# Kernel tuning notes

Measured on AMD Instinct MI355X. Metric: run time of the kernel, lower is better.

The kernel has to match this reference:

```python
"""Two layers of a hybrid chunk-causal streaming encoder: parallel MLA + forgetting-attention branches, one inference step.

Each layer: h = RMSNorm(x); one combined input projection h @ w_in whose columns are partitioned into
  [MLA q-latent | MLA kv-latent | MLA rotary key | MLA SiLU gate | FoX q | FoX k | FoX v | FoX forget logits | FoX SiLU gate | merge gate A | merge gate B].
Branch A is multi-head latent attention (low-rank q and kv, decoupled rotary key) with the block-causal chunk mask (CHUNK=64).
Branch B is forgetting attention: logits + sum_{s<j<=t} log f_j, mask s <= t, no positional encoding.
Each branch output is multiplied by SiLU of its gate path, projected to D_MODEL, and the two are merged with
per-channel sigmoid gates computed from h. Then one output projection and a residual add. A final RMSNorm follows the stack.

Inputs:
  x_prompt (BATCH, SEQ, D_MODEL), x_sample (DEC_BATCH, DEC_SEQ, D_MODEL)
  cache_mla_ckv   (DEPTH, DEC_BATCH, PAST_LEN, KV_LORA)   normalised kv latent
  cache_mla_krope (DEPTH, DEC_BATCH, PAST_LEN, ROPE_DIM)  rotated decoupled key
  cache_fox_k     (DEPTH, DEC_BATCH, PAST_LEN, FOX_H, FOX_DH)
  cache_fox_v     (DEPTH, DEC_BATCH, PAST_LEN, FOX_H, FOX_DH)
  cache_fox_logf  (DEPTH, DEC_BATCH, PAST_LEN, FOX_H)     per-row log forget values
  weights stacked with leading DEPTH axis, final_g (D_MODEL,)
Output tuple:
  (y_prompt (BATCH,SEQ,D_MODEL), y_sample (DEC_BATCH,DEC_SEQ,D_MODEL),
   p_ckv (DEPTH,BATCH,SEQ,KV_LORA), p_krope (DEPTH,BATCH,SEQ,ROPE_DIM),
   p_fk (DEPTH,BATCH,SEQ,FOX_H,FOX_DH), p_fv (DEPTH,BATCH,SEQ,FOX_H,FOX_DH), p_logf (DEPTH,BATCH,SEQ,FOX_H),
   s_ckv (DEPTH,DEC_BATCH,DEC_SEQ,KV_LORA), s_krope (DEPTH,DEC_BATCH,DEC_SEQ,ROPE_DIM),
   s_fk (DEPTH,DEC_BATCH,DEC_SEQ,FOX_H,FOX_DH), s_fv (DEPTH,DEC_BATCH,DEC_SEQ,FOX_H,FOX_DH), s_logf (DEPTH,DEC_BATCH,DEC_SEQ,FOX_H))
"""
import math
import jax, jax.numpy as jnp
from jax import lax
import numpy as np

D_MODEL = 1024
BATCH = 1
SEQ = 16384
DEPTH = 2
DEC_BATCH = 16
DEC_SEQ = 16
PAST_LEN = 1024

CHUNK = 64
QBLOCK = 128
MLA_H = 8
NOPE_DIM = 64
ROPE_DIM = 32
MLA_DV = 64
Q_LORA = 384
KV_LORA = 256
MLA_W = MLA_H * MLA_DV
MLA_SCALE = 1.0 / math.sqrt(NOPE_DIM + ROPE_DIM)
ROPE_THETA = 10000.0
FOX_H = 8
FOX_DH = 64
FOX_W = FOX_H * FOX_DH
FOX_SCALE = 1.0 / math.sqrt(FOX_DH)
IN_SIZES = (Q_LORA, KV_LORA, ROPE_DIM, MLA_W, FOX_W, FOX_W, FOX_W, FOX_H, FOX_W, D_MODEL, D_MODEL)
IN_WIDTH = Q_LORA + KV_LORA + ROPE_DIM + MLA_W + 4 * FOX_W + FOX_H + 2 * D_MODEL
EPS = 1e-6
NEG = -1e30


def rmsnorm(x, g):
    x32 = x.astype(jnp.float32)
    y = x32 * lax.rsqrt(jnp.mean(x32 * x32, axis=-1, keepdims=True) + EPS)
    return (y * g.astype(jnp.float32)).astype(x.dtype)


def rope(x, pos):
    half = x.shape[-1] // 2
    inv = jnp.exp(-math.log(ROPE_THETA) * jnp.arange(half, dtype=jnp.float32) / half)
    ang = pos.astype(jnp.float32)[:, None] * inv[None, :]
    cos = jnp.cos(ang)[:, None, :].astype(x.dtype)
    sin = jnp.sin(ang)[:, None, :].astype(x.dtype)
    x1, x2 = x[..., :half], x[..., half:]
    return jnp.concatenate([x1 * cos - x2 * sin, x1 * sin + x2 * cos], axis=-1)


def project(h, pos, w_in, g_q, w_uq, g_kv, b_f):
    B, T, _ = h.shape
    z = h @ w_in
    offs = np.cumsum(IN_SIZES)[:-1].tolist()
    z_cq, z_ckv, z_kr, za, fq, fk, fv, zf, zb, ga, gb = jnp.split(z, offs, axis=-1)
    cq = rmsnorm(z_cq, g_q)
    q = (cq @ w_uq).reshape(B, T, MLA_H, NOPE_DIM + ROPE_DIM)
    q = jnp.concatenate([q[..., :NOPE_DIM], rope(q[..., NOPE_DIM:], pos)], axis=-1)
    ckv = rmsnorm(z_ckv, g_kv)
    kr = rope(z_kr[:, :, None, :], pos)[:, :, 0, :]
    fq = fq.reshape(B, T, FOX_H, FOX_DH)
    fk = fk.reshape(B, T, FOX_H, FOX_DH)
    fv = fv.reshape(B, T, FOX_H, FOX_DH)
    logf = jax.nn.log_sigmoid((zf + b_f).astype(jnp.float32))
    return q, ckv, kr, za, fq, fk, fv, logf, zb, ga, gb


def mla_expand(ckv, kr, w_ukv):
    B, L, _ = ckv.shape
    kv = (ckv @ w_ukv).reshape(B, L, MLA_H, NOPE_DIM + MLA_DV)
    k = jnp.concatenate([kv[..., :NOPE_DIM], jnp.broadcast_to(kr[:, :, None, :], (B, L, MLA_H, ROPE_DIM))], axis=-1)
    return k, kv[..., NOPE_DIM:]


def attend(q, k, v, qpos, kpos, scale, chunk_causal, cq=None, ck=None):
    s = jnp.einsum('bqhd,bkhd->bhqk', q, k).astype(jnp.float32) * scale
    if cq is not None:
        s = s + (jnp.transpose(cq, (0, 2, 1))[:, :, :, None] - jnp.transpose(ck, (0, 2, 1))[:, :, None, :])
    if chunk_causal:
        ok = (kpos[None, :] // CHUNK) <= (qpos[:, None] // CHUNK)
    else:
        ok = kpos[None, :] <= qpos[:, None]
    s = jnp.where(ok, s, NEG)
    p = jax.nn.softmax(s, axis=-1).astype(v.dtype)
    return jnp.einsum('bhqk,bkhd->bqhd', p, v)


def blocked_attend(q, k, v, pos, scale, chunk_causal, cum=None):
    B, S, H, D = q.shape
    nb = S // QBLOCK
    qb = q.reshape(B, nb, QBLOCK, H, D).swapaxes(0, 1)
    pb = pos.reshape(nb, QBLOCK)
    if cum is None:
        out = lax.map(lambda a: attend(a[0], k, v, a[1], pos, scale, chunk_causal), (qb, pb))
    else:
        cb = cum.reshape(B, nb, QBLOCK, H).swapaxes(0, 1)
        out = lax.map(lambda a: attend(a[0], k, v, a[1], pos, scale, chunk_causal, a[2], cum), (qb, pb, cb))
    return out.swapaxes(0, 1).reshape(B, S, H, v.shape[-1])


def merge(o_a, za, o_b, zb, ga, gb, w_oa, w_ob, w_out):
    B, T = o_a.shape[:2]
    a = (o_a.reshape(B, T, MLA_W) * jax.nn.silu(za)) @ w_oa
    b = (o_b.reshape(B, T, FOX_W) * jax.nn.silu(zb)) @ w_ob
    return (jax.nn.sigmoid(ga) * a + jax.nn.sigmoid(gb) * b) @ w_out


def setup_inputs(seed: int = 0) -> dict:
    key = jax.random.key(seed)
    ks = jax.random.split(key, 24)
    n = lambda k, s, sc: jax.random.normal(k, s, jnp.float32) * sc
    return {
        "x_prompt": n(ks[0], (BATCH, SEQ, D_MODEL), 1.0),
        "x_sample": n(ks[1], (DEC_BATCH, DEC_SEQ, D_MODEL), 1.0),
        "cache_mla_ckv": n(ks[2], (DEPTH, DEC_BATCH, PAST_LEN, KV_LORA), 1.0),
        "cache_mla_krope": n(ks[3], (DEPTH, DEC_BATCH, PAST_LEN, ROPE_DIM), 1.0),
        "cache_fox_k": n(ks[4], (DEPTH, DEC_BATCH, PAST_LEN, FOX_H, FOX_DH), 1.0),
        "cache_fox_v": n(ks[5], (DEPTH, DEC_BATCH, PAST_LEN, FOX_H, FOX_DH), 1.0),
        "cache_fox_logf": jax.nn.log_sigmoid(2.0 + n(ks[6], (DEPTH, DEC_BATCH, PAST_LEN, FOX_H), 0.5)),
        "norm_g": 1.0 + n(ks[7], (DEPTH, D_MODEL), 0.02),
        "w_in": n(ks[8], (DEPTH, D_MODEL, IN_WIDTH), D_MODEL ** -0.5),
        "g_q": 1.0 + n(ks[9], (DEPTH, Q_LORA), 0.02),
        "w_uq": n(ks[10], (DEPTH, Q_LORA, MLA_H * (NOPE_DIM + ROPE_DIM)), Q_LORA ** -0.5),
        "g_kv": 1.0 + n(ks[11], (DEPTH, KV_LORA), 0.02),
        "w_ukv": n(ks[12], (DEPTH, KV_LORA, MLA_H * (NOPE_DIM + MLA_DV)), KV_LORA ** -0.5),
        "b_f": 2.0 + n(ks[13], (DEPTH, FOX_H), 0.5),
        "w_oa": n(ks[14], (DEPTH, MLA_W, D_MODEL), MLA_W ** -0.5),
        "w_ob": n(ks[15], (DEPTH, FOX_W, D_MODEL), FOX_W ** -0.5),
        "w_out": n(ks[16], (DEPTH, D_MODEL, D_MODEL), D_MODEL ** -0.5),
        "final_g": 1.0 + n(ks[17], (D_MODEL,), 0.02),
    }


def reference(x_prompt, x_sample, cache_mla_ckv, cache_mla_krope, cache_fox_k, cache_fox_v, cache_fox_logf,
              norm_g, w_in, g_q, w_uq, g_kv, w_ukv, b_f, w_oa, w_ob, w_out, final_g):
    S = x_prompt.shape[1]
    T = x_sample.shape[1]
    P = cache_mla_ckv.shape[2]
    pos_p = jnp.arange(S, dtype=jnp.int32)
    pos_s = P + jnp.arange(T, dtype=jnp.int32)
    kpos_s = jnp.arange(P + T, dtype=jnp.int32)
    xp, xs = x_prompt, x_sample
    p_ckv, p_kr, p_fk, p_fv, p_lf = [], [], [], [], []
    s_ckv, s_kr, s_fk, s_fv, s_lf = [], [], [], [], []
    for l in range(DEPTH):
        h = rmsnorm(xp, norm_g[l])
        q, ckv, kr, za, fq, fk, fv, logf, zb, ga, gb = project(h, pos_p, w_in[l], g_q[l], w_uq[l], g_kv[l], b_f[l])
        k_a, v_a = mla_expand(ckv, kr, w_ukv[l])
        o_a = blocked_attend(q, k_a, v_a, pos_p, MLA_SCALE, True)
        cum = jnp.cumsum(logf, axis=1)
        o_b = blocked_attend(fq, fk, fv, pos_p, FOX_SCALE, False, cum)
        xp = xp + merge(o_a, za, o_b, zb, ga, gb, w_oa[l], w_ob[l], w_out[l])
        p_ckv.append(ckv); p_kr.append(kr); p_fk.append(fk); p_fv.append(fv); p_lf.append(logf)

        h = rmsnorm(xs, norm_g[l])
        q, ckv, kr, za, fq, fk, fv, logf, zb, ga, gb = project(h, pos_s, w_in[l], g_q[l], w_uq[l], g_kv[l], b_f[l])
        ckv_all = jnp.concatenate([cache_mla_ckv[l].astype(ckv.dtype), ckv], axis=1)
        kr_all = jnp.concatenate([cache_mla_krope[l].astype(kr.dtype), kr], axis=1)
        k_a, v_a = mla_expand(ckv_all, kr_all, w_ukv[l])
        o_a = attend(q, k_a, v_a, pos_s, kpos_s, MLA_SCALE, True)
        fk_all = jnp.concatenate([cache_fox_k[l].astype(fk.dtype), fk], axis=1)
        fv_all = jnp.concatenate([cache_fox_v[l].astype(fv.dtype), fv], axis=1)
        cum = jnp.cumsum(jnp.concatenate([cache_fox_logf[l].astype(jnp.float32), logf], axis=1), axis=1)
        o_b = attend(fq, fk_all, fv_all, pos_s, kpos_s, FOX_SCALE, False, cum[:, P:], cum)
        xs = xs + merge(o_a, za, o_b, zb, ga, gb, w_oa[l], w_ob[l], w_out[l])
        s_ckv.append(ckv); s_kr.append(kr); s_fk.append(fk); s_fv.append(fv); s_lf.append(logf)

    y_prompt = rmsnorm(xp, final_g)
    y_sample = rmsnorm(xs, final_g)
    return (y_prompt, y_sample,
            jnp.stack(p_ckv), jnp.stack(p_kr), jnp.stack(p_fk), jnp.stack(p_fv), jnp.stack(p_lf),
            jnp.stack(s_ckv), jnp.stack(s_kr), jnp.stack(s_fk), jnp.stack(s_fv), jnp.stack(s_lf))
```

## Files before the change

kernel.hip:

```cpp
#include <hip/hip_runtime.h>
#include <hip/hip_cooperative_groups.h>
#include <cstdio>
#include <cstdint>
namespace cg = cooperative_groups;
namespace pg8 {
#define PG8_LAS __attribute__((address_space(3)))
typedef unsigned short bf16_t;
typedef short bf16x8 __attribute__((ext_vector_type(8)));
typedef float f32x4 __attribute__((ext_vector_type(4)));
typedef unsigned u32x4 __attribute__((ext_vector_type(4)));
constexpr int BM = 256, BK = 64, HALF = 128, HTB = HALF * BK * 2  , STAGE_BYTES = 8 * HTB, NXCD = 8, WGM = 8;

__host__ __device__ __forceinline__ int lds_byte(int r, int c) { const int st = (r >> 4) * 2 + (c >> 5), rr = r & 15, cc = c & 31, ob = rr * 64 + cc * 2; return st * 1024 + (ob ^ (((ob >> 9) & 1) << 5)); }
__host__ __device__ __forceinline__ void stage_rc(int b, int& R, int& C) { const int st = b / 1024, sb = b % 1024, swz = sb ^ (((sb >> 9) & 1) << 5); R = (st >> 1) * 16 + swz / 64; C = (st & 1) * 32 + (swz % 64) / 2; }
__host__ __device__ __forceinline__ int perm32(int rho) { const int n = rho >> 4, i = rho & 15; return 8 * (i >> 2) + 4 * n + (i & 3); }

struct Unit { int pm, pn; };
struct Gemm { const bf16_t* A; const bf16_t* Bt; int M, N, K; };

struct StaticOrder {
    int nM, nN, nwg, G, c;
    __host__ __device__ void init(int M, int N, int G_, int c_) { nM = M / BM; nN = N / BM; nwg = nM * nN; G = G_; c = c_; }
    __host__ __device__ bool next(int i, Unit& u) const {
        const long L = (long)i * G + c; if (L >= nwg) return false;
// ... 75 lines not shown
            PG8_LDA(At, 0, 1); PG8_STAGE(PG8_SB(0, 0), b2, voffB); PG8_STAGE(PG8_SB(0, 1), b2 + hstep, voffB); PG8_STAGE(PG8_SA(0, 0), a2, voffA);
            PG8_WAIT_V(8); PG8_WAIT_L(0); PG8_BAR; PG8_MMA(1, 0, At, B0); PG8_MMA(1, 1, At, B1); PG8_BAR; PG8_SCHED;
            PG8_LDB(B0, 1, 0); PG8_LDB(B1, 1, 1); PG8_SCHED; PG8_LDA(At, 1, 0); PG8_STAGE(PG8_SA(0, 1), a2 + hstep, voffA);
            PG8_WAIT_V(8); PG8_WAIT_L(0); PG8_BAR; PG8_MMA(0, 0, At, B0); PG8_MMA(0, 1, At, B1); PG8_BAR; PG8_SCHED;
            PG8_LDA(At, 1, 1); PG8_STAGE(PG8_SB(1, 0), b3, voffB); PG8_STAGE(PG8_SB(1, 1), b3 + hstep, voffB); PG8_STAGE(PG8_SA(1, 0), a3, voffA);
            PG8_WAIT_V(8); PG8_WAIT_L(0); PG8_BAR; PG8_MMA(1, 0, At, B0); PG8_MMA(1, 1, At, B1); PG8_BAR; PG8_SCHED;
            } else {
            PG8_LDB(B0, 0, 0); PG8_SCHED; PG8_LDA(At, 0, 0); PG8_STAGE(PG8_SA(1, 1), a1 + hstep, voffA);
            PG8_WAIT_L(8); PG8_BAR; PG8_WAIT_L(0); PG8_MMA(0, 0, At, B0); PG8_BAR; PG8_SCHED;
            PG8_LDB(B1, 0, 1); PG8_STAGE(PG8_SB(0, 0), b2, voffB);
            PG8_BAR; PG8_WAIT_L(0); PG8_MMA(0, 1, At, B1); PG8_BAR;
            PG8_LDA(At, 0, 1); PG8_STAGE(PG8_SA(0, 0), a2, voffA);
            PG8_BAR; PG8_WAIT_L(0); PG8_MMA(1, 0, At, B0); PG8_BAR; PG8_SCHED;
            PG8_STAGE(PG8_SB(0, 1), b2 + hstep, voffB);
            PG8_WAIT_V(6); PG8_BAR; PG8_MMA(1, 1, At, B1); PG8_BAR;
            PG8_LDB(B0, 1, 0); PG8_SCHED; PG8_LDA(At, 1, 0); PG8_STAGE(PG8_SA(0, 1), a2 + hstep, voffA);
            PG8_WAIT_L(8); PG8_BAR; PG8_WAIT_L(0); PG8_MMA(0, 0, At, B0); PG8_BAR; PG8_SCHED;
            PG8_LDB(B1, 1, 1); PG8_STAGE(PG8_SB(1, 0), b3, voffB);
            PG8_BAR; PG8_WAIT_L(0); PG8_MMA(0, 1, At, B1); PG8_BAR;
            PG8_LDA(At, 1, 1); PG8_STAGE(PG8_SA(1, 0), a3, voffA);
            PG8_BAR; PG8_WAIT_L(0); PG8_MMA(1, 0, At, B0); PG8_BAR; PG8_SCHED;
            PG8_STAGE(PG8_SB(1, 1), b3 + hstep, voffB);
            PG8_WAIT_V(6); PG8_BAR; PG8_MMA(1, 1, At, B1); PG8_BAR;
            }
        }
        if constexpr (ALIGN_EPI) { if (wr == 0) PG8_BAR; }
        if constexpr (!Epi::AFTER_DRAIN) { E(acc, cur, wr, wc, fr, fq); S.done(cur); }
        if (!has_next) break;
#pragma unroll
        for (int a = 0; a < 2; ++a)
#pragma unroll
            for (int b = 0; b < 2; ++b)
#pragma unroll
                for (int m = 0; m < 4; ++m)
#pragma unroll
                    for (int n = 0; n < 2; ++n) acc[a][b][m][n] = (f32x4){0.f, 0.f, 0.f, 0.f};
        cur = nxt; cA = nA; cB = nB; ++ui;
        if constexpr (ALIGN_EPI) { if (wr == 1) PG8_BAR; }
    }
    PG8_WAIT_V(0);
    if constexpr (!ALIGN_EPI) { if (wr == 0) PG8_BAR; }
    PG8_BAR;
    if constexpr (Epi::AFTER_DRAIN) { E.fused(acc, cur, wr, wc, fr, fq, lds, wid, lane); S.done(cur); }
#undef PG8_SA
#undef PG8_SB
#undef PG8_STAGE
#undef PG8_LDA
#undef PG8_LDB
#undef PG8_MMA
#undef PG8_WAIT_V
#undef PG8_WAIT_L
#undef PG8_BAR
#undef PG8_SCHED
}
}

#ifndef MK_MULTI
#define MK_MULTI 0
#endif
#define LAS __attribute__((address_space(3)))
using pg8::bf16_t; using pg8::bf16x8; using pg8::f32x4; using pg8::u32x4; using pg8::Unit;
typedef float f32x16 __attribute__((ext_vector_type(16)));
typedef float f32x2v __attribute__((ext_vector_type(2)));
typedef unsigned u32x2 __attribute__((ext_vector_type(2)));

constexpr int MP = 16384, MSM = 256, MT = MP + MSM;
constexpr int DM = 1024, NIN = 5376, NINSRC = 5288;
constexpr int PAST = 1024, TKEYS = 1040;
constexpr float LOG2E = 1.4426950408889634f;
constexpr float C2F = 0.125f * LOG2E;
constexpr float C2M = 0.10206207261596577f * LOG2E;
constexpr float EPSN = 1e-6f;
constexpr float NEGB = -1e30f;

constexpr size_t MiB = 1u << 20;
constexpr size_t WS_W = 0;
constexpr size_t W_IN = 0, W_UQ = 11 * MiB, W_UK = 11 * MiB + 768 * 1024, W_UV = 12 * MiB, W_OA = 12 * MiB + 512 * 1024, W_OB = 13 * MiB + 512 * 1024, W_OUT = 14 * MiB + 512 * 1024;
constexpr size_t WS_A1 = 17 * MiB;
constexpr size_t WS_A2 = 50 * MiB;
constexpr size_t WS_SA = 83 * MiB, WS_SB = 99 * MiB + 512 * 1024;
constexpr size_t WS_GA = 116 * MiB, WS_GB = 149 * MiB;
constexpr size_t WS_VTF = 182 * MiB;
constexpr size_t WS_MISC = 198 * MiB + 512 * 1024;
constexpr size_t MI_KR = 0, MI_TAB = MiB + 256 * 1024, MI_LOGF = 3 * MiB + 256 * 1024, MI_CUM2 = 4 * MiB, MI_CUMS = 4 * MiB + 512 * 1024, MI_KMAX = 5 * MiB + 256 * 1024, MI_BAR = 5 * MiB + 320 * 1024, MI_RSQ = 5 * MiB + 336 * 1024, MI_RSK = MI_RSQ + 66560;
constexpr size_t WS_A8 = 204 * MiB;
constexpr size_t A8_QF = 0, A8_KF = 16 * MiB + 256 * 1024, A8_KN = 32 * MiB + 512 * 1024, A8_VTM = 48 * MiB + 512 * 1024;
constexpr size_t WS_CQ = 269 * MiB;
constexpr size_t WS_END = 282 * MiB;

constexpr size_t O_Y = 0, O_PCKV = 17039360, O_PKR = 25427968, O_PFK = 26476544, O_PFV = 43253760, O_PLF = 60030976,
                 O_SCKV = 60293120, O_SKR = 60424192, O_SFK = 60440576, O_SFV = 60702720, O_SLF = 60964864, O_TOTAL = 60968960;

constexpr int LDS_BYTES = 132096;

struct Params { const float* in[18]; float* out; unsigned char* ws; int ph_lo, ph_hi; };

__device__ __forceinline__ float bf2f(unsigned short u) { return __uint_as_float((unsigned)u << 16); }
__device__ __forceinline__ unsigned f2bf(float f) { unsigned u = __builtin_bit_cast(unsigned, f); return (u + 0x7fffu + ((u >> 16) & 1u)) >> 16; }
__device__ __forceinline__ unsigned pk2(float lo, float hi) { return f2bf(lo) | (f2bf(hi) << 16); }
__device__ __forceinline__ float wave_sum(float v) {
#pragma unroll
    for (int o = 1; o < 64; o <<= 1) v += __shfl_xor(v, o);
    return v;
}
__device__ __forceinline__ float wave_max(float v) {
#pragma unroll
    for (int o = 1; o < 64; o <<= 1) v = fmaxf(v, __shfl_xor(v, o));
    return v;
}
__device__ __forceinline__ float sigmoidf_(float x) { return __builtin_amdgcn_rcpf(1.0f + __builtin_amdgcn_exp2f(x * -1.4426950408889634f)); }


__device__ __forceinline__ const float* ldptr(LAS unsigned char* lds, int k) {
    const LAS unsigned* t = (const LAS unsigned*)(lds + 131072) + 2 * k; const unsigned lo = __builtin_amdgcn_readfirstlane(t[0]), hi = __builtin_amdgcn_readfirstlane(t[1]);
    return (const float*)(const __attribute__((address_space(1))) float*)(((unsigned long long)hi << 32) | (unsigned long long)lo);
}
#define PIN_(k) ldptr(lds, (k))
#define POUT_ ((float*)ldptr(lds, 18))
#define PWS_ ((unsigned char*)ldptr(lds, 19))
#define EPI_FOREACH(...) \
    _Pragma("unroll") for (int ai = 0; ai < 2; ++ai) _Pragma("unroll") for (int m = 0; m < 4; ++m) { \
        int rt = ai * 128 + wr * 64 + m * 16 + fr; asm volatile("" : "+v"(rt)); const int row = u.pm * 256 + rt; (void)row; \
        _Pragma("unroll") for (int bj = 0; bj < 2; ++bj) { f32x4 v0 = acc[ai][bj][m][0], v1 = acc[ai][bj][m][1]; int ct = bj * 128 + wc * 32 + fq * 8; asm volatile("" : "+v"(ct)); __VA_ARGS__ } asm volatile("" ::: "memory"); }

__device__ __forceinline__ void st8f(float* p, f32x4 a, f32x4 b) { *(f32x4*)p = a; *(f32x4*)(p + 4) = b; }
__device__ __forceinline__ void st8b(bf16_t* p, f32x4 a, f32x4 b) { u32x4 w; w.x = pg8::cvt_pk_bf16(a[0], a[1]); w.y = pg8::cvt_pk_bf16(a[2], a[3]); w.z = pg8::cvt_pk_bf16(b[0], b[1]); w.w = pg8::cvt_pk_bf16(b[2], b[3]); *(u32x4*)p = w; }
__device__ __forceinline__ void ld8b(const bf16_t* p, f32x4& a, f32x4& b) { const u32x4 w = *(const u32x4*)p;
    a[0] = __uint_as_float(w.x << 16); a[1] = __uint_as_float(w.x & 0xffff0000u); a[2] = __uint_as_float(w.y << 16); a[3] = __uint_as_float(w.y & 0xffff0000u);
    b[0] = __uint_as_float(w.z << 16); b[1] = __uint_as_float(w.z & 0xffff0000u); b[2] = __uint_as_float(w.w << 16); b[3] = __uint_as_float(w.w & 0xffff0000u); }

__device__ __forceinline__ void rope8(f32x4& v0, f32x4& v1, const float* tabrow, int fq) {
    const int i0 = (fq & 1) * 8;
    const f32x4 c0 = *(const f32x4*)(tabrow + i0), c1 = *(const f32x4*)(tabrow + i0 + 4), s0 = *(const f32x4*)(tabrow + 16 + i0), s1 = *(const f32x4*)(tabrow + 16 + i0 + 4);
    f32x4 p0, p1;
#pragma unroll
    for (int j = 0; j < 4; ++j) { p0[j] = __shfl_xor(v0[j], 32); p1[j] = __shfl_xor(v1[j], 32); }
    if (fq < 2) { v0 = v0 * c0 - p0 * s0; v1 = v1 * c1 - p1 * s1; }
    else        { v0 = p0 * s0 + v0 * c0; v1 = p1 * s1 + v1 * c1; }
}

#define CQ_PART(col_) do { const int c_ = (col_); float ss_ = (v0[0] * v0[0] + v0[1] * v0[1]) + (v0[2] * v0[2] + v0[3] * v0[3]) + (v1[0] * v1[0] + v1[1] * v1[1]) + (v1[2] * v1[2] + v1[3] * v1[3]); \
        ss_ += __shfl_xor(ss_, 16); ss_ += __shfl_xor(ss_, 32); if (fq == 0) atomicAdd(RSQ + row, ss_); \
        const f32x4 g0_ = *(const f32x4*)(gq + c_), g1_ = *(const f32x4*)(gq + c_ + 4); st8b(CQ + (size_t)row * 384 + c_, v0 * g0_, v1 * g1_); } while (0)
struct EpiIn {
    static constexpr bool PERM = true, AFTER_DRAIN = false;
    bf16_t *CQ, *CKV; float *RSQ, *RSK; const float *gq, *gkv; bf16_t *SA, *SB, *Qf, *Kf, *GA, *GB, *KR; float* LOGF; const float* TAB; const float* bfv; float* out; int layer;
    __device__ __forceinline__ void operator()(const f32x4 (&acc)[2][2][4][2], const Unit& u, int wr, int wc, int fr, int fq) const {
        const int pn = u.pn; const bool samp = (u.pm == 64); const int L = layer;
        if (pn == 0) { EPI_FOREACH( CQ_PART(ct); ) }
        else if (pn == 1) {
            EPI_FOREACH(
                if (bj == 0) { CQ_PART(256 + ct); }
                else if (wc == 0) {
                    const int pos = samp ? (PAST + (rt & 15)) : row;
                    rope8(v0, v1, TAB + (size_t)pos * 32, fq);
                    float* o = samp ? (out + O_SKR + (size_t)L * MSM * 32 + (size_t)rt * 32) : (out + O_PKR + (size_t)L * MP * 32 + (size_t)row * 32);
                    st8f(o + fq * 8, v0, v1); st8b(KR + (size_t)row * 32 + fq * 8, v0, v1);
                } else if (wc == 1 && fq == 0) {
                    float lf[8];
                    _Pragma("unroll")
                    for (int j = 0; j < 8; ++j) { const float x = (j < 4 ? v0[j] : v1[j - 4]) + bfv[j]; lf[j] = fminf(x, 0.f) - log1pf(expf(-fabsf(x))); }
                    float* o = samp ? (out + O_SLF + (size_t)L * MSM * 8 + (size_t)rt * 8) : (out + O_PLF + (size_t)L * MP * 8 + (size_t)row * 8);
                    const f32x4 a = {lf[0], lf[1], lf[2], lf[3]}, b = {lf[4], lf[5], lf[6], lf[7]};
                    st8f(o, a, b); st8f(LOGF + (size_t)row * 8, a, b);
                }
            )
        }
        else if (pn == 2) { float* o = samp ? (out + O_SCKV + (size_t)L * MSM * 256) : (out + O_PCKV + (size_t)L * MP * 256);
            EPI_FOREACH( st8f(o + (size_t)(samp ? rt : row) * 256 + ct, v0, v1);
                { float ss_ = (v0[0] * v0[0] + v0[1] * v0[1]) + (v0[2] * v0[2] + v0[3] * v0[3]) + (v1[0] * v1[0] + v1[1] * v1[1]) + (v1[2] * v1[2] + v1[3] * v1[3]); ss_ += __shfl_xor(ss_, 16); ss_ += __shfl_xor(ss_, 32);
                  if (fq == 0) atomicAdd(RSK + row, ss_);
                  const f32x4 g0_ = *(const f32x4*)(gkv + ct), g1_ = *(const f32x4*)(gkv + ct + 4); st8b(CKV + (size_t)row * 256 + ct, v0 * g0_, v1 * g1_); } ) }
        else if (pn < 7) { bf16_t* o = (pn < 5) ? SA : SB; const int cb = ((pn - 3) & 1) * 256;
            EPI_FOREACH(
                _Pragma("unroll")
                for (int j = 0; j < 4; ++j) { v0[j] = v0[j] * sigmoidf_(v0[j]); v1[j] = v1[j] * sigmoidf_(v1[j]); }
                st8b(o + (size_t)row * 512 + cb + ct, v0, v1); ) }
        else if (pn < 9) { const int cb = (pn - 7) * 256;
            EPI_FOREACH( v0 = v0 * C2F; v1 = v1 * C2F; st8b(Qf + (size_t)row * 512 + cb + ct, v0, v1); ) }
        else if (pn < 11) { const int cb = (pn - 9) * 256; float* o = samp ? (out + O_SFK + (size_t)L * MSM * 512) : (out + O_PFK + (size_t)L * MP * 512);
            EPI_FOREACH( st8f(o + (size_t)(samp ? rt : row) * 512 + cb + ct, v0, v1); st8b(Kf + (size_t)row * 512 + cb + ct, v0, v1); ) }
        else if (pn < 13) { const int cb = (pn - 11) * 256; float* o = samp ? (out + O_SFV + (size_t)L * MSM * 512) : (out + O_PFV + (size_t)L * MP * 512);
            EPI_FOREACH( st8f(o + (size_t)(samp ? rt : row) * 512 + cb + ct, v0, v1); ) }
        else { bf16_t* o = (pn < 17) ? GA : GB; const int cb = ((pn - 13) & 3) * 256;
            EPI_FOREACH(
                _Pragma("unroll")
                for (int j = 0; j < 4; ++j) { v0[j] = sigmoidf_(v0[j]); v1[j] = sigmoidf_(v1[j]); }
                st8b(o + (size_t)row * 1024 + cb + ct, v0, v1); ) }
    }
};
struct EpiPlain {
    static constexpr bool PERM = true, AFTER_DRAIN = false;
    bf16_t* O; int ldc; const float* RS; int mode;
    __device__ __forceinline__ void operator()(const f32x4 (&acc)[2][2][4][2], const Unit& u, int wr, int wc, int fr, int fq) const {
        if (mode == 0) { EPI_FOREACH( st8b(O + (size_t)row * ldc + u.pn * 256 + ct, v0, v1); ) }
        else if (mode == 1) { EPI_FOREACH( const float sc_ = __builtin_amdgcn_rsqf(RS[row] * (1.f / 256.f) + EPSN); st8b(O + (size_t)row * ldc + u.pn * 256 + ct, v0 * sc_, v1 * sc_); ) }
        else { EPI_FOREACH( const int c_ = u.pn * 256 + ct; f32x4 r0_ = *(const f32x4*)(RS + c_), r1_ = *(const f32x4*)(RS + c_ + 4);
                _Pragma("unroll") for (int j = 0; j < 4; ++j) { v0[j] *= __builtin_amdgcn_rsqf(r0_[j] * (1.f / 256.f) + EPSN); v1[j] *= __builtin_amdgcn_rsqf(r1_[j] * (1.f / 256.f) + EPSN); }
                st8b(O + (size_t)row * ldc + c_, v0, v1); ) }
    }
};
struct EpiQ {
    static constexpr bool PERM = true, AFTER_DRAIN = false;
    bf16_t* Qm; const float* TAB; const float* RSQ;
    __device__ __forceinline__ void operator()(const f32x4 (&acc)[2][2][4][2], const Unit& u, int wr, int wc, int fr, int fq) const {
        const bool samp = (u.pm == 64);
        if (u.pn < 2) { EPI_FOREACH( const float sc_ = C2M * __builtin_amdgcn_rsqf(RSQ[row] * (1.f / 384.f) + EPSN); v0 = v0 * sc_; v1 = v1 * sc_; st8b(Qm + (size_t)row * 768 + u.pn * 256 + ct, v0, v1); ) }
        else { EPI_FOREACH( const int pos = samp ? (PAST + (rt & 15)) : row; rope8(v0, v1, TAB + (size_t)pos * 32, fq); const float sc_ = C2M * __builtin_amdgcn_rsqf(RSQ[row] * (1.f / 384.f) + EPSN); v0 = v0 * sc_; v1 = v1 * sc_; st8b(Qm + (size_t)row * 768 + 512 + ct, v0, v1); ) }
    }
};
__device__ __forceinline__ void unpk8(const u32x4 w, f32x4& a, f32x4& b) {
    a[0] = __uint_as_float(w.x << 16); a[1] = __uint_as_float(w.x & 0xffff0000u); a[2] = __uint_as_float(w.y << 16); a[3] = __uint_as_float(w.y & 0xffff0000u);
    b[0] = __uint_as_float(w.z << 16); b[1] = __uint_as_float(w.z & 0xffff0000u); b[2] = __uint_as_float(w.w << 16); b[3] = __uint_as_float(w.w & 0xffff0000u); }
#define EPI_ROWOFF(gi_, off_) size_t off_; { int rt_ = ((gi_) >> 2) * 128 + wr * 64 + ((gi_) & 3) * 16 + fr; asm volatile("" : "+v"(rt_)); off_ = (size_t)(u.pm * 256 + rt_) * 1024 + u.pn * 256 + wc * 32 + fq * 8; }
struct EpiGateA {
    static constexpr bool PERM = true, AFTER_DRAIN = false;
    const bf16_t* G; bf16_t* U;
    __device__ __forceinline__ void operator()(const f32x4 (&acc)[2][2][4][2], const Unit& u, int wr, int wc, int fr, int fq) const {
        u32x4 cur[2], nxt[2];
        { EPI_ROWOFF(0, o0_) cur[0] = *(const u32x4*)(G + o0_); cur[1] = *(const u32x4*)(G + o0_ + 128); }
#pragma unroll
        for (int gi = 0; gi < 8; ++gi) {
            if (gi < 7) { EPI_ROWOFF(gi + 1, on_) nxt[0] = *(const u32x4*)(G + on_); nxt[1] = *(const u32x4*)(G + on_ + 128); }
            EPI_ROWOFF(gi, o_)
#pragma unroll
            for (int bj = 0; bj < 2; ++bj) { f32x4 g0, g1; unpk8(cur[bj], g0, g1); st8b(U + o_ + bj * 128, acc[gi >> 2][bj][gi & 3][0] * g0, acc[gi >> 2][bj][gi & 3][1] * g1); }
            asm volatile("" ::: "memory");
            cur[0] = nxt[0]; cur[1] = nxt[1];
        }
    }
};
struct EpiGateB {
    static constexpr bool PERM = true, AFTER_DRAIN = false;
    const bf16_t* G; bf16_t* U;
    __device__ __forceinline__ void operator()(const f32x4 (&acc)[2][2][4][2], const Unit& u, int wr, int wc, int fr, int fq) const {
        u32x4 cg[2], cu[2], ng[2], nu[2];
        { EPI_ROWOFF(0, o0_) cg[0] = *(const u32x4*)(G + o0_); cg[1] = *(const u32x4*)(G + o0_ + 128); cu[0] = *(const u32x4*)(U + o0_); cu[1] = *(const u32x4*)(U + o0_ + 128); }
#pragma unroll
        for (int gi = 0; gi < 8; ++gi) {
            if (gi < 7) { EPI_ROWOFF(gi + 1, on_) ng[0] = *(const u32x4*)(G + on_); ng[1] = *(const u32x4*)(G + on_ + 128); nu[0] = *(const u32x4*)(U + on_); nu[1] = *(const u32x4*)(U + on_ + 128); }
            EPI_ROWOFF(gi, o_)
#pragma unroll
            for (int bj = 0; bj < 2; ++bj) { f32x4 g0, g1, a0, a1; unpk8(cg[bj], g0, g1); unpk8(cu[bj], a0, a1);
                st8b(U + o_ + bj * 128, a0 + acc[gi >> 2][bj][gi & 3][0] * g0, a1 + acc[gi >> 2][bj][gi & 3][1] * g1); }
            asm volatile("" ::: "memory");
            cg[0] = ng[0]; cg[1] = ng[1]; cu[0] = nu[0]; cu[1] = nu[1];
        }
    }
};
struct EpiOut {
    static constexpr bool PERM = true, AFTER_DRAIN = false;
    const float* xp; const float* xs; float* y; int layer;
    __device__ __forceinline__ void operator()(const f32x4 (&acc)[2][2][4][2], const Unit& u, int wr, int wc, int fr, int fq) const {
        const float* rb = (layer == 0) ? xp : (const float*)y;
        f32x4 cur[2][2], nxt[2][2];
        { EPI_ROWOFF(0, o0_) cur[0][0] = *(const f32x4*)(rb + o0_); cur[0][1] = *(const f32x4*)(rb + o0_ + 4); cur[1][0] = *(const f32x4*)(rb + o0_ + 128); cur[1][1] = *(const f32x4*)(rb + o0_ + 132); }
#pragma unroll
        for (int gi = 0; gi < 8; ++gi) {
            if (gi < 7) { EPI_ROWOFF(gi + 1, on_) nxt[0][0] = *(const f32x4*)(rb + on_); nxt[0][1] = *(const f32x4*)(rb + on_ + 4); nxt[1][0] = *(const f32x4*)(rb + on_ + 128); nxt[1][1] = *(const f32x4*)(rb + on_ + 132); }
            EPI_ROWOFF(gi, o_)
#pragma unroll
            for (int bj = 0; bj < 2; ++bj) st8f(y + o_ + bj * 128, cur[bj][0] + acc[gi >> 2][bj][gi & 3][0], cur[bj][1] + acc[gi >> 2][bj][gi & 3][1]);
            asm volatile("" ::: "memory");
#pragma unroll
            for (int bj = 0; bj < 2; ++bj) { cur[bj][0] = nxt[bj][0]; cur[bj][1] = nxt[bj][1]; }
        }
    }
};

__device__ __forceinline__ int src_col(int mode, int n) {
    if (mode == 0) {
        if (n < 384) return n;
        if (n < 416) return 640 + (n - 384);
        if (n < 424) return 2720 + (n - 416);
        if (n < 512) return -1;
        if (n < 768) return 384 + (n - 512);
        if (n < 1280) return 672 + (n - 768);
        if (n < 1792) return 2728 + (n - 1280);
        if (n < 2304) return 1184 + (n - 1792);
        if (n < 2816) return 1696 + (n - 2304);
        if (n < 3328) return 2208 + (n - 2816);
        if (n < 4352) return 3240 + (n - 3328);
        return 4264 + (n - 4352);
    }
    if (mode == 1) { if (n < 512) return (n >> 6) * 96 + (n & 63); const int m = n - 512; return (m >> 5) * 96 + 64 + (m & 31); }
    if (mode == 2) return (n >> 6) * 128 + (n & 63);
    if (mode == 3) return (n >> 6) * 128 + 64 + (n & 63);
    return n;
}
__device__ __forceinline__ void tr_item(const float* W, int K, int Nsrc, int nblk, bf16_t* WT, int mode, LAS float* scr, int item, int lane) {
    const int kb = item / nblk, nb = item % nblk, k0 = 64 * kb, n0 = 32 * nb;
    const int sc = src_col(mode, n0 + (lane & 31));
#pragma unroll 32
    for (int i = 0; i < 32; ++i) { const int kk = 2 * i + (lane >> 5); scr[kk * 33 + (lane & 31)] = (sc >= 0) ? W[(size_t)(k0 + kk) * Nsrc + sc] : 0.f; }
    asm volatile("s_waitcnt lgkmcnt(0)" ::: "memory");
    const int c = lane & 7;
#pragma unroll
    for (int j = 0; j < 4; ++j) { const int n = (lane >> 3) + 8 * j; const LAS float* s = scr + (8 * c) * 33 + n;
        u32x4 o; o.x = pk2(s[0 * 33], s[1 * 33]); o.y = pk2(s[2 * 33], s[3 * 33]); o.z = pk2(s[4 * 33], s[5 * 33]); o.w = pk2(s[6 * 33], s[7 * 33]);
        *(u32x4*)(WT + (size_t)(n0 + n) * K + k0 + 8 * c) = o; }
    asm volatile("s_waitcnt lgkmcnt(0)" ::: "memory");
}
__device__ __forceinline__ void convert_weights(int l, LAS unsigned char* lds, int gw, int NGW, int wave, int lane) {
    LAS float* scr = (LAS float*)(lds + wave * 16384);
    unsigned char* wb = PWS_ + WS_W;
    const float* w_in = PIN_(8) + (size_t)l * DM * NINSRC; const float* w_uq = PIN_(10) + (size_t)l * 384 * 768; const float* w_ukv = PIN_(12) + (size_t)l * 256 * 1024;
    const float* w_oa = PIN_(14) + (size_t)l * 512 * 1024; const float* w_ob = PIN_(15) + (size_t)l * 512 * 1024; const float* w_out = PIN_(16) + (size_t)l * 1024 * 1024;
    constexpr int I_IN = 16 * (NIN / 32), I_UQ = 6 * 24, I_UK = 4 * 16, I_OA = 8 * 32, I_OUT = 16 * 32;
    constexpr int NITEMS = I_IN + I_UQ + 2 * I_UK + 2 * I_OA + I_OUT;
    for (int it = gw; it < NITEMS; it += NGW) {
        int r = it;
        if (r < I_IN) { tr_item(w_in, 1024, NINSRC, NIN / 32, (bf16_t*)(wb + W_IN), 0, scr, r, lane); continue; } r -= I_IN;
        if (r < I_UQ) { tr_item(w_uq, 384, 768, 24, (bf16_t*)(wb + W_UQ), 1, scr, r, lane); continue; } r -= I_UQ;
        if (r < I_UK) { tr_item(w_ukv, 256, 1024, 16, (bf16_t*)(wb + W_UK), 2, scr, r, lane); continue; } r -= I_UK;
        if (r < I_UK) { tr_item(w_ukv, 256, 1024, 16, (bf16_t*)(wb + W_UV), 3, scr, r, lane); continue; } r -= I_UK;
        if (r < I_OA) { tr_item(w_oa, 512, 1024, 32, (bf16_t*)(wb + W_OA), 4, scr, r, lane); continue; } r -= I_OA;
        if (r < I_OA) { tr_item(w_ob, 512, 1024, 32, (bf16_t*)(wb + W_OB), 4, scr, r, lane); continue; } r -= I_OA;
        tr_item(w_out, 1024, 1024, 32, (bf16_t*)(wb + W_OUT), 4, scr, r, lane);
    }
}
__device__ __forceinline__ void rms_row_1024(const float* xrow, const float* g, bf16_t* hout, float* fout, int lane) {
    const f32x4* xr = (const f32x4*)xrow + lane; const f32x4* gr = (const f32x4*)g + lane;
    f32x4 v[4]; float s = 0.f;
#pragma unroll
    for (int j = 0; j < 4; ++j) { v[j] = xr[64 * j]; s += (v[j].x * v[j].x + v[j].y * v[j].y) + (v[j].z * v[j].z + v[j].w * v[j].w); }
    const float inv = 1.0f / sqrtf(wave_sum(s) * (1.f / 1024.f) + EPSN);
#pragma unroll
    for (int j = 0; j < 4; ++j) { const f32x4 o = v[j] * inv * gr[64 * j];
        if (hout) { u32x2 w; w.x = pk2(o.x, o.y); w.y = pk2(o.z, o.w); *((u32x2*)hout + lane + 64 * j) = w; }
        else *((f32x4*)fout + lane + 64 * j) = o; }
}

__device__ __forceinline__ void rms_rows2_1024(const float* x1, const float* x2, const float* g, bf16_t* h1, bf16_t* h2, int lane) {
    const f32x4* a = (const f32x4*)x1 + lane; const f32x4* b = (const f32x4*)(x2 ? x2 : x1) + lane; const f32x4* gr = (const f32x4*)g + lane;
    f32x4 v[4], u[4]; float s1 = 0.f, s2 = 0.f;
#pragma unroll
    for (int j = 0; j < 4; ++j) { v[j] = a[64 * j]; u[j] = b[64 * j]; }
#pragma unroll
    for (int j = 0; j < 4; ++j) { s1 += (v[j].x * v[j].x + v[j].y * v[j].y) + (v[j].z * v[j].z + v[j].w * v[j].w); s2 += (u[j].x * u[j].x + u[j].y * u[j].y) + (u[j].z * u[j].z + u[j].w * u[j].w); }
#pragma unroll
    for (int o = 1; o < 64; o <<= 1) { s1 += __shfl_xor(s1, o); s2 += __shfl_xor(s2, o); }
    const float i1 = 1.0f / sqrtf(s1 * (1.f / 1024.f) + EPSN), i2 = 1.0f / sqrtf(s2 * (1.f / 1024.f) + EPSN);
#pragma unroll
    for (int j = 0; j < 4; ++j) { const f32x4 gg = gr[64 * j]; const f32x4 o1 = v[j] * i1 * gg, o2 = u[j] * i2 * gg;
        u32x2 w1; w1.x = pk2(o1.x, o1.y); w1.y = pk2(o1.z, o1.w); *((u32x2*)h1 + lane + 64 * j) = w1;
        if (h2) { u32x2 w2; w2.x = pk2(o2.x, o2.y); w2.y = pk2(o2.z, o2.w); *((u32x2*)h2 + lane + 64 * j) = w2; } }
}

__device__ __forceinline__ void rms_rows2_f32(float* x1, float* x2, const float* g, int lane) {
// ... 404 lines not shown
            const double inv = exp(-9.210340371976184 * (double)i / 16.0); const double rev = (double)pos * inv * 0.15915494309189535; const float fr_ = (float)(rev - rint(rev));
            TAB[(size_t)pos * 32 + i] = __builtin_amdgcn_cosf(fr_); TAB[(size_t)pos * 32 + 16 + i] = __builtin_amdgcn_sinf(fr_); }
#endif

    }
    SEAM(0);
#pragma unroll
    for (int l = 0; l < 2; ++l) {
        const int pb = 1 + 7 * l;
        if (IN(pb)) { PH_LOCALS

#ifndef T_SKIP_P1A
            EpiIn E{CQ, CKV, RSQ, RSK, PIN_(9) + l * 384, PIN_(11) + l * 256, SA, SB, Qf, Kf, GA, GB, KR, LOGF, TAB, PIN_(13) + l * 8, out, l};
            run_gemm(lds, H, Wt_in, MT, NIN, DM, 0, E);
#endif


#ifndef T_SKIP_P1B
            EpiPlain E2{VTF, MT, nullptr, 0};
            run_gemm(lds, Wt_in + (size_t)2816 * DM, H, 512, MT, DM, 88, E2);
#endif

        }
        SEAM(pb);
        if (IN(pb + 2)) { PH_LOCALS

#ifndef T_SKIP_P3
#ifndef T_SKIP_P3A
            EpiQ EQ{Qm, TAB, RSQ}; run_gemm(lds, CQ, Wt_uq, MT, 768, 384, 0, EQ);
#endif
#ifndef T_SKIP_P3B
            EpiPlain EK{Kn, 512, RSK, 1}; run_gemm(lds, CKV, Wt_uk, MP, 512, 256, 200, EK);
#endif
#ifndef T_SKIP_P3C
            EpiPlain EV{VTM, MT, RSK, 2}; run_gemm(lds, Wt_uv, CKV, 512, MP, 256, 328, EV);
#endif
#endif
            { const float* gkv = PIN_(11) + l * 256;
              const f32x4 g = *((const f32x4*)gkv + lane);
              for (int r = gw; r < MT; r += 4 * NGW) {
                  float* zr[4]; f32x4 v[4]; float rs[4];
#pragma unroll
                  for (int j = 0; j < 4; ++j) { const int rr = (r + j * NGW < MT) ? r + j * NGW : r;
                      zr[j] = (rr < MP) ? out + O_PCKV + (size_t)l * MP * 256 + (size_t)rr * 256 : out + O_SCKV + (size_t)l * MSM * 256 + (size_t)(rr - MP) * 256;
                      v[j] = *((const f32x4*)zr[j] + lane); rs[j] = RSK[rr]; }
#pragma unroll
                  for (int j = 0; j < 4; ++j) if (j == 0 || r + j * NGW < MT) *((f32x4*)zr[j] + lane) = v[j] * (1.0f / sqrtf(rs[j] * (1.f / 256.f) + EPSN)) * g; } }
            for (int job = gw; job < 2048; job += NGW) {
                const int hh = job >> 8, tt = job & 255; const bf16_t* kr_ = Kf + (size_t)(tt * 64 + lane) * 512 + hh * 64; float ss = 0.f;
#pragma unroll
                for (int c = 0; c < 8; ++c) { f32x4 a0, a1; ld8b(kr_ + c * 8, a0, a1); ss += (a0[0] * a0[0] + a0[1] * a0[1]) + (a0[2] * a0[2] + a0[3] * a0[3]) + (a1[0] * a1[0] + a1[1] * a1[1]) + (a1[2] * a1[2] + a1[3] * a1[3]); }
                const float nm = wave_max(sqrtf(ss) * 1.002f); if (lane == 0) KMAX[job] = nm; }
            for (int hh = bxl; hh < 8; hh += G) {
                LAS double* part = (LAS double*)lds; double loc = 0.0; float vals[32];
#pragma unroll
                for (int i = 0; i < 32; ++i) { vals[i] = LOGF[(size_t)(tid * 32 + i) * 8 + hh]; loc += (double)vals[i]; }
                double inc = loc;
#pragma unroll
                for (int o = 1; o < 64; o <<= 1) { const double t_ = __shfl_up(inc, o); if (lane >= o) inc += t_; }
                if (lane == 63) part[wave] = inc;
                __syncthreads();
                double pre = inc - loc; for (int w2 = 0; w2 < wave; ++w2) pre += part[w2];
#pragma unroll
                for (int i = 0; i < 32; ++i) { pre += (double)vals[i]; CUM2[(size_t)hh * MP + tid * 32 + i] = (float)(pre * 1.4426950408889634); }
                __syncthreads();
            }
            for (int jw = NGW - 1 - gw; jw < 128; jw += NGW) {
                const int b = jw >> 3, hh = jw & 7; const float* cl = PIN_(6) + (size_t)l * 16 * PAST * 8 + (size_t)b * PAST * 8 + hh;
                float vals[17]; double loc = 0.0;
#pragma unroll
                for (int i = 0; i < 17; ++i) { const int j = lane * 17 + i; float v = 0.f; if (j < PAST) v = cl[(size_t)j * 8]; else if (j < TKEYS) v = LOGF[(size_t)(MP + b * 16 + j - PAST) * 8 + hh]; vals[i] = v; loc += (double)v; }
                double inc = loc;
#pragma unroll
                for (int o = 1; o < 64; o <<= 1) { const double t_ = __shfl_up(inc, o); if (lane >= o) inc += t_; }
                double pre = inc - loc;
#pragma unroll
                for (int i = 0; i < 17; ++i) { const int j = lane * 17 + i; pre += (double)vals[i]; if (j < TKEYS) CUMS[(size_t)jw * TKEYS + j] = (float)pre; }
            }

        }
        SEAM(pb + 2);
        if (IN(pb + 3)) { PH_LOCALS
            const int vcu = (G % 8 == 0) ? (bxl % 8) * (G / 8) + bxl / 8 : bxl;
            for (int it = vcu; it < 768; it += G) {
                int tid2 = threadIdx.x; asm volatile("" : "+v"(tid2)); LAS unsigned char* lds2 = lds0; asm volatile("" : "+s"(lds2));
                const int ty = it >> 8, idx = it & 255;

#ifndef T_SKIP_P4A
                if (ty == 0) { AttnP a{Qf, Kf, nullptr, VTF, MT, CUM2, SB, KMAX, SB}; const int hh = idx >> 5, s = idx & 31;
                    attn_unit_prompt<64, true>(a, hh, 63 - s, lds2, tid2); __syncthreads(); attn_unit_prompt<64, true>(a, hh, s, lds2, tid2); __syncthreads(); }
#endif


#ifndef T_SKIP_P4B
                if (ty == 1) { AttnP a{Qm, Kn, KR, VTM, MT, nullptr, SA, nullptr, SA}; const int hh = idx >> 5, s = idx & 31;
                    attn_unit_prompt<96, false>(a, hh, 63 - s, lds2, tid2); __syncthreads(); attn_unit_prompt<96, false>(a, hh, s, lds2, tid2); __syncthreads(); }
#endif


#ifndef T_SKIP_P4C
                if (ty == 2) { if (idx < 128) sample_mla_unit(l, idx >> 3, idx & 7, lds2, tid2); else sample_fox_unit(l, (idx - 128) >> 3, idx & 7, lds2, tid2); }
#endif

            }
        }
        SEAM(pb + 3);
        if (IN(pb + 4)) { PH_LOCALS

#ifndef T_SKIP_P5
            for (int blk = bxl; blk < 256; blk += G) {
                const int rb = blk >> 5, cb = blk & 31, row0 = MP + 32 * rb, col0 = 32 * cb, r32 = lane & 31, hi = lane >> 5;
                LAS float* PA = (LAS float*)lds; LAS float* PB = (LAS float*)(lds + 32768);
                const f32x16 accA = mini_acc<4>(SA + (size_t)row0 * 512, 512, Wt_oa + (size_t)col0 * 512, 512, wave, r32, hi);
                const f32x16 accB = mini_acc<4>(SB + (size_t)row0 * 512, 512, Wt_ob + (size_t)col0 * 512, 512, wave, r32, hi);
                mini_put(PA, accA, wave, r32, hi); mini_put(PB, accB, wave, r32, hi);
                __syncthreads();
                for (int e = tid; e < 1024; e += 512) { const int i_ = e >> 5, j_ = e & 31; const size_t idx = (size_t)(row0 + i_) * 1024 + col0 + j_;
                    U[idx] = (bf16_t)f2bf(bf2f(GA[idx]) * mini_sum(PA, i_, j_) + bf2f(GB[idx]) * mini_sum(PB, i_, j_)); }
                __syncthreads();
            }
            EpiGateA EA{GA, U}; run_gemm(lds, SA, Wt_oa, MP, DM, 512, 0, EA);
            EpiGateB EB{GB, U}; run_gemm(lds, SB, Wt_ob, MP, DM, 512, 0, EB);
#endif

        }
        SEAM(pb + 4);
        if (IN(pb + 5)) { PH_LOCALS
#ifndef T_SKIP_P6
for (int blk = bxl; blk < 256; blk += G) {
                const int rb = blk >> 5, cb = blk & 31, row0 = MP + 32 * rb, col0 = 32 * cb, r32 = lane & 31, hi = lane >> 5;
                LAS float* PA = (LAS float*)lds;
                const f32x16 accA = mini_acc<8>(U + (size_t)row0 * 1024, 1024, Wt_out + (size_t)col0 * 1024, 1024, wave, r32, hi);
                mini_put(PA, accA, wave, r32, hi);
                __syncthreads();
                for (int e = tid; e < 1024; e += 512) { const int i_ = e >> 5, j_ = e & 31; const size_t idx = (size_t)(row0 + i_) * 1024 + col0 + j_;
                    const float res = (l == 0) ? xs[(size_t)(row0 - MP + i_) * 1024 + col0 + j_] : out[O_Y + idx];
                    out[O_Y + idx] = res + mini_sum(PA, i_, j_); }
                __syncthreads();
            }
            EpiOut EO{xp, xs, out + O_Y, l}; run_gemm(lds, U, Wt_out, MP, DM, DM, 0, EO);
#endif
 }
        SEAM(pb + 5);
        if (IN(pb + 6)) { PH_LOCALS

#ifndef T_SKIP_P7
            if (l == 0) { convert_weights(1, lds, gw, NGW, wave, lane);
                for (int e = bxl * 512 + tid; e < 2 * MT; e += G * 512) RSQ[e] = 0.f;
                for (int r = gw; r < MT; r += 2 * NGW) { const int r2 = r + NGW; const bool h2_ = r2 < MT;
                    rms_rows2_1024(out + O_Y + (size_t)r * DM, h2_ ? out + O_Y + (size_t)r2 * DM : nullptr, PIN_(7) + DM, H + (size_t)r * DM, h2_ ? H + (size_t)r2 * DM : nullptr, lane); } }
            else { for (int r = gw; r < MT; r += 2 * NGW) { const int r2 = r + NGW; rms_rows2_f32(out + O_Y + (size_t)r * DM, r2 < MT ? out + O_Y + (size_t)r2 * DM : nullptr, PIN_(17), lane); } }
#endif

        }
        if (l == 0) SEAM(pb + 6);
    }
#undef IN
#undef SEAM
}

extern "C" void kernel_launch(void* const* d_in, const int* in_sizes, int n_in, void* d_out, int out_size, void* d_ws, size_t ws_size, hipStream_t stream) {
    static int grid = 0;
    if (grid == 0) {
        if (n_in != 18 || out_size != (int)O_TOTAL || ws_size < WS_END) { fprintf(stderr, "kernel_launch: unexpected shapes (n_in %d, out %d, ws %zu)\n", n_in, out_size, ws_size); grid = -1; return; }
        int dev = 0, cus = 0, per_cu = 0;
        hipGetDevice(&dev); hipDeviceGetAttribute(&cus, hipDeviceAttributeMultiprocessorCount, dev);
        hipFuncSetAttribute((const void*)mk_fwd, hipFuncAttributeMaxDynamicSharedMemorySize, LDS_BYTES);
        hipOccupancyMaxActiveBlocksPerMultiprocessor(&per_cu, (const void*)mk_fwd, 512, LDS_BYTES);
        (void)hipGetLastError();
        if (per_cu < 1) per_cu = 1;
        grid = cus * 1;
        if (grid <= 0) grid = 256;
    }
    if (grid < 0) return;
    Params p{};
    for (int i = 0; i < 18; ++i) p.in[i] = (const float*)d_in[i];
    p.out = (float*)d_out; p.ws = (unsigned char*)d_ws;
#if MK_MULTI
    for (int ph = 0; ph < 15; ++ph) { p.ph_lo = ph; p.ph_hi = ph + 1; hipLaunchKernelGGL(mk_fwd, dim3(grid), dim3(512), LDS_BYTES, stream, p); }
#else
    p.ph_lo = 0; p.ph_hi = 15;
    if (hipMemsetAsync((char*)d_ws + WS_MISC + MI_BAR, 0, XCD_BAR_WORDS * 4, stream) != hipSuccess) { fprintf(stderr, "kernel_launch: memset of the barrier words failed\n"); return; }
    void* args[] = {&p};
    hipError_t e = hipLaunchCooperativeKernel((const void*)mk_fwd, dim3(grid), dim3(512), args, LDS_BYTES, stream);
    if (e != hipSuccess) fprintf(stderr, "cooperative launch failed: %s (grid %d)\n", hipGetErrorString(e), grid);
#endif
}
```

Before: 2.244 ms.

## Schedule FoX prompt attention via atomic work queue; simplify gate epilogues

The attention phase changes from a static three-way round-robin over 768 units to a static loop over 256 units, each pairing an MLA prompt unit with a sample unit. The FoX prompt attention units are then claimed dynamically through a global atomic counter, longest query blocks first, so blocks that finish early take more work. This targets load imbalance from the causal workload's uneven unit costs. The GateA/GateB/Out epilogues also drop their manual software-prefetch pipelining in favour of a simple per-element load/store loop, and EpiOut gains an explicit residual path from xs for sample rows in layer 0. The dynamic queue costs one atomic plus two block barriers per unit, and the memset is widened to also clear the counters.

```diff
diff --git a/kernel.hip b/kernel.hip
--- a/kernel.hip
+++ b/kernel.hip
@@ -181,7 +181,7 @@
 constexpr size_t WS_GA = 116 * MiB, WS_GB = 149 * MiB;
 constexpr size_t WS_VTF = 182 * MiB;
 constexpr size_t WS_MISC = 198 * MiB + 512 * 1024;
-constexpr size_t MI_KR = 0, MI_TAB = MiB + 256 * 1024, MI_LOGF = 3 * MiB + 256 * 1024, MI_CUM2 = 4 * MiB, MI_CUMS = 4 * MiB + 512 * 1024, MI_KMAX = 5 * MiB + 256 * 1024, MI_BAR = 5 * MiB + 320 * 1024, MI_RSQ = 5 * MiB + 336 * 1024, MI_RSK = MI_RSQ + 66560;
+constexpr size_t MI_KR = 0, MI_TAB = MiB + 256 * 1024, MI_LOGF = 3 * MiB + 256 * 1024, MI_CUM2 = 4 * MiB, MI_CUMS = 4 * MiB + 512 * 1024, MI_KMAX = 5 * MiB + 256 * 1024, MI_BAR = 5 * MiB + 320 * 1024, MI_QCNT = MI_BAR + 14336  , MI_RSQ = 5 * MiB + 336 * 1024, MI_RSK = MI_RSQ + 66560;
 constexpr size_t WS_A8 = 204 * MiB;
 constexpr size_t A8_QF = 0, A8_KF = 16 * MiB + 256 * 1024, A8_KN = 32 * MiB + 512 * 1024, A8_VTM = 48 * MiB + 512 * 1024;
 constexpr size_t WS_CQ = 269 * MiB;
@@ -308,62 +308,29 @@
         else { EPI_FOREACH( const int pos = samp ? (PAST + (rt & 15)) : row; rope8(v0, v1, TAB + (size_t)pos * 32, fq); const float sc_ = C2M * __builtin_amdgcn_rsqf(RSQ[row] * (1.f / 384.f) + EPSN); v0 = v0 * sc_; v1 = v1 * sc_; st8b(Qm + (size_t)row * 768 + 512 + ct, v0, v1); ) }
     }
 };
-__device__ __forceinline__ void unpk8(const u32x4 w, f32x4& a, f32x4& b) {
-    a[0] = __uint_as_float(w.x << 16); a[1] = __uint_as_float(w.x & 0xffff0000u); a[2] = __uint_as_float(w.y << 16); a[3] = __uint_as_float(w.y & 0xffff0000u);
-    b[0] = __uint_as_float(w.z << 16); b[1] = __uint_as_float(w.z & 0xffff0000u); b[2] = __uint_as_float(w.w << 16); b[3] = __uint_as_float(w.w & 0xffff0000u); }
-#define EPI_ROWOFF(gi_, off_) size_t off_; { int rt_ = ((gi_) >> 2) * 128 + wr * 64 + ((gi_) & 3) * 16 + fr; asm volatile("" : "+v"(rt_)); off_ = (size_t)(u.pm * 256 + rt_) * 1024 + u.pn * 256 + wc * 32 + fq * 8; }
 struct EpiGateA {
     static constexpr bool PERM = true, AFTER_DRAIN = false;
     const bf16_t* G; bf16_t* U;
     __device__ __forceinline__ void operator()(const f32x4 (&acc)[2][2][4][2], const Unit& u, int wr, int wc, int fr, int fq) const {
-        u32x4 cur[2], nxt[2];
-        { EPI_ROWOFF(0, o0_) cur[0] = *(const u32x4*)(G + o0_); cur[1] = *(const u32x4*)(G + o0_ + 128); }
-#pragma unroll
-        for (int gi = 0; gi < 8; ++gi) {
-            if (gi < 7) { EPI_ROWOFF(gi + 1, on_) nxt[0] = *(const u32x4*)(G + on_); nxt[1] = *(const u32x4*)(G + on_ + 128); }
-            EPI_ROWOFF(gi, o_)
-#pragma unroll
-            for (int bj = 0; bj < 2; ++bj) { f32x4 g0, g1; unpk8(cur[bj], g0, g1); st8b(U + o_ + bj * 128, acc[gi >> 2][bj][gi & 3][0] * g0, acc[gi >> 2][bj][gi & 3][1] * g1); }
-            asm volatile("" ::: "memory");
-            cur[0] = nxt[0]; cur[1] = nxt[1];
-        }
+        EPI_FOREACH( const size_t o = (size_t)row * 1024 + u.pn * 256 + ct; f32x4 g0, g1; ld8b(G + o, g0, g1); st8b(U + o, v0 * g0, v1 * g1); )
     }
 };
 struct EpiGateB {
     static constexpr bool PERM = true, AFTER_DRAIN = false;
     const bf16_t* G; bf16_t* U;
     __device__ __forceinline__ void operator()(const f32x4 (&acc)[2][2][4][2], const Unit& u, int wr, int wc, int fr, int fq) const {
-        u32x4 cg[2], cu[2], ng[2], nu[2];
-        { EPI_ROWOFF(0, o0_) cg[0] = *(const u32x4*)(G + o0_); cg[1] = *(const u32x4*)(G + o0_ + 128); cu[0] = *(const u32x4*)(U + o0_); cu[1] = *(const u32x4*)(U + o0_ + 128); }
-#pragma unroll
-        for (int gi = 0; gi < 8; ++gi) {
-            if (gi < 7) { EPI_ROWOFF(gi + 1, on_) ng[0] = *(const u32x4*)(G + on_); ng[1] = *(const u32x4*)(G + on_ + 128); nu[0] = *(const u32x4*)(U + on_); nu[1] = *(const u32x4*)(U + on_ + 128); }
-            EPI_ROWOFF(gi, o_)
-#pragma unroll
-            for (int bj = 0; bj < 2; ++bj) { f32x4 g0, g1, a0, a1; unpk8(cg[bj], g0, g1); unpk8(cu[bj], a0, a1);
-                st8b(U + o_ + bj * 128, a0 + acc[gi >> 2][bj][gi & 3][0] * g0, a1 + acc[gi >> 2][bj][gi & 3][1] * g1); }
-            asm volatile("" ::: "memory");
-            cg[0] = ng[0]; cg[1] = ng[1]; cu[0] = nu[0]; cu[1] = nu[1];
-        }
+        EPI_FOREACH( const size_t o = (size_t)row * 1024 + u.pn * 256 + ct; f32x4 g0, g1; ld8b(G + o, g0, g1);
+            f32x4 a0, a1; ld8b(U + o, a0, a1); st8b(U + o, a0 + v0 * g0, a1 + v1 * g1); )
     }
 };
 struct EpiOut {
     static constexpr bool PERM = true, AFTER_DRAIN = false;
     const float* xp; const float* xs; float* y; int layer;
     __device__ __forceinline__ void operator()(const f32x4 (&acc)[2][2][4][2], const Unit& u, int wr, int wc, int fr, int fq) const {
-        const float* rb = (layer == 0) ? xp : (const float*)y;
-        f32x4 cur[2][2], nxt[2][2];
-        { EPI_ROWOFF(0, o0_) cur[0][0] = *(const f32x4*)(rb + o0_); cur[0][1] = *(const f32x4*)(rb + o0_ + 4); cur[1][0] = *(const f32x4*)(rb + o0_ + 128); cur[1][1] = *(const f32x4*)(rb + o0_ + 132); }
-#pragma unroll
-        for (int gi = 0; gi < 8; ++gi) {
-            if (gi < 7) { EPI_ROWOFF(gi + 1, on_) nxt[0][0] = *(const f32x4*)(rb + on_); nxt[0][1] = *(const f32x4*)(rb + on_ + 4); nxt[1][0] = *(const f32x4*)(rb + on_ + 128); nxt[1][1] = *(const f32x4*)(rb + on_ + 132); }
-            EPI_ROWOFF(gi, o_)
-#pragma unroll
-            for (int bj = 0; bj < 2; ++bj) st8f(y + o_ + bj * 128, cur[bj][0] + acc[gi >> 2][bj][gi & 3][0], cur[bj][1] + acc[gi >> 2][bj][gi & 3][1]);
-            asm volatile("" ::: "memory");
-#pragma unroll
-            for (int bj = 0; bj < 2; ++bj) { cur[bj][0] = nxt[bj][0]; cur[bj][1] = nxt[bj][1]; }
-        }
+        const bool samp = (u.pm == 64);
+        EPI_FOREACH( const size_t o = (size_t)row * 1024 + u.pn * 256 + ct;
+            const float* r = (layer == 0) ? (samp ? xs + (size_t)rt * 1024 + u.pn * 256 + ct : xp + o) : (const float*)(y + o);
+            const f32x4 r0 = *(const f32x4*)r, r1 = *(const f32x4*)(r + 4); st8f(y + o, r0 + v0, r1 + v1); )
     }
 };
 
@@ -934,27 +901,23 @@
         SEAM(pb + 2);
         if (IN(pb + 3)) { PH_LOCALS
             const int vcu = (G % 8 == 0) ? (bxl % 8) * (G / 8) + bxl / 8 : bxl;
-            for (int it = vcu; it < 768; it += G) {
+            for (int it = vcu; it < 256; it += G) {
                 int tid2 = threadIdx.x; asm volatile("" : "+v"(tid2)); LAS unsigned char* lds2 = lds0; asm volatile("" : "+s"(lds2));
-                const int ty = it >> 8, idx = it & 255;
-
-#ifndef T_SKIP_P4A
-                if (ty == 0) { AttnP a{Qf, Kf, nullptr, VTF, MT, CUM2, SB, KMAX, SB}; const int hh = idx >> 5, s = idx & 31;
-                    attn_unit_prompt<64, true>(a, hh, 63 - s, lds2, tid2); __syncthreads(); attn_unit_prompt<64, true>(a, hh, s, lds2, tid2); __syncthreads(); }
-#endif
-
-
-#ifndef T_SKIP_P4B
-                if (ty == 1) { AttnP a{Qm, Kn, KR, VTM, MT, nullptr, SA, nullptr, SA}; const int hh = idx >> 5, s = idx & 31;
-                    attn_unit_prompt<96, false>(a, hh, 63 - s, lds2, tid2); __syncthreads(); attn_unit_prompt<96, false>(a, hh, s, lds2, tid2); __syncthreads(); }
-#endif
-
-
-#ifndef T_SKIP_P4C
-                if (ty == 2) { if (idx < 128) sample_mla_unit(l, idx >> 3, idx & 7, lds2, tid2); else sample_fox_unit(l, (idx - 128) >> 3, idx & 7, lds2, tid2); }
-#endif
-
+                { AttnP a{Qm, Kn, KR, VTM, MT, nullptr, SA, nullptr, SA}; const int hh = it >> 5, s = it & 31;
+                  attn_unit_prompt<96, false>(a, hh, 63 - s, lds2, tid2); __syncthreads(); attn_unit_prompt<96, false>(a, hh, s, lds2, tid2); __syncthreads(); }
+                if (it < 128) sample_mla_unit(l, it >> 3, it & 7, lds2, tid2); else sample_fox_unit(l, (it - 128) >> 3, it & 7, lds2, tid2);
             }
+            { unsigned* qh = (unsigned*)(ws + WS_MISC + MI_QCNT) + 32 * l; LAS int* qs = (LAS int*)(lds0 + 131072 + 768);
+              for (;;) {
+                  int tid2 = threadIdx.x; asm volatile("" : "+v"(tid2)); LAS unsigned char* lds2 = lds0; asm volatile("" : "+s"(lds2));
+                  if (tid2 == 0) qs[0] = (int)__hip_atomic_fetch_add(qh, 1u, __ATOMIC_RELAXED, __HIP_MEMORY_SCOPE_AGENT);
+                  __syncthreads();
+                  const int uq = qs[0];
+                  __syncthreads();
+                  if (uq >= 512) break;
+                  AttnP a{Qf, Kf, nullptr, VTF, MT, CUM2, SB, KMAX, SB};
+                  attn_unit_prompt<64, true>(a, uq & 7, 63 - (uq >> 3), lds2, tid2); __syncthreads();
+              } }
         }
         SEAM(pb + 3);
         if (IN(pb + 4)) { PH_LOCALS
@@ -1032,7 +995,7 @@
     for (int ph = 0; ph < 15; ++ph) { p.ph_lo = ph; p.ph_hi = ph + 1; hipLaunchKernelGGL(mk_fwd, dim3(grid), dim3(512), LDS_BYTES, stream, p); }
 #else
     p.ph_lo = 0; p.ph_hi = 15;
-    if (hipMemsetAsync((char*)d_ws + WS_MISC + MI_BAR, 0, XCD_BAR_WORDS * 4, stream) != hipSuccess) { fprintf(stderr, "kernel_launch: memset of the barrier words failed\n"); return; }
+    if (hipMemsetAsync((char*)d_ws + WS_MISC + MI_BAR, 0, 14336 + 256, stream) != hipSuccess) { fprintf(stderr, "kernel_launch: memset of the barrier words failed\n"); return; }
     void* args[] = {&p};
     hipError_t e = hipLaunchCooperativeKernel((const void*)mk_fwd, dim3(grid), dim3(512), args, LDS_BYTES, stream);
     if (e != hipSuccess) fprintf(stderr, "cooperative launch failed: %s (grid %d)\n", hipGetErrorString(e), grid);
```

Result: faster. 2.168 ms (-3.4%).
